# Kernel optimization log

Measured on AMD Instinct MI355X. Metric: run time of the kernel, lower is better.

The kernel has to match this reference:

```python
"""Hybrid diffusion / flow-matching backbone: 4 post-norm (DeepNorm) layers over latent tokens with an un-noised context prefix.

Each layer = [adaLN-modulated parallel token-mixer sub-layer] + [adaLN-modulated squared-ReLU MLP sub-layer].
The token-mixer sub-layer runs three branches on the same normalised, modulated input, all fed by ONE combined input projection:
  A: FNet-style Fourier mixing (real part of a 2-D DFT over (positions, group channels)) on 4 channel groups,
  B: multi-head latent attention (low-rank compressed KV, decoupled 2-D rotary key),
  C: grouped-query attention with per-head RMS-normalised q/k and 2-D axial rotary positions,
each projected to D_MODEL, merged with per-channel sigmoid gates (one per branch), then ONE output projection.
Context tokens share all weights, are modulated by c_ctx, and read only context tokens; latent queries attend in one
softmax to all latent keys plus all context keys.

Inputs: x (BATCH, SEQ, D_MODEL), c (BATCH, D_MODEL), ctx (BATCH, CTX_LEN, D_MODEL), c_ctx (D_MODEL,), per-layer weights
stacked on a leading DEPTH axis. Output: latent stream (BATCH, SEQ, D_MODEL).
"""
import jax, jax.numpy as jnp
from jax import lax

D_MODEL = 1024
BATCH = 8
SEQ = 2048
DEPTH = 4

CTX_LEN = 256
GRID_W = 64
Q_BLOCK = 128
ROPE_THETA = 10000.0
EPS = 1e-6

F_GROUPS = 4
F_GROUP_DIM = 128
F_WIDTH = F_GROUPS * F_GROUP_DIM
MLA_HEADS = 8
MLA_Q_RANK = 256
MLA_KV_RANK = 256
MLA_NOPE_DIM = 64
MLA_ROPE_DIM = 32
MLA_QK_DIM = MLA_NOPE_DIM + MLA_ROPE_DIM
MLA_V_DIM = 64
MLA_WIDTH = MLA_HEADS * MLA_V_DIM
GQA_HEADS = 8
GQA_KV_HEADS = 2
GQA_GROUP = GQA_HEADS // GQA_KV_HEADS
GQA_HEAD_DIM = 64
GQA_WIDTH = GQA_HEADS * GQA_HEAD_DIM
GQA_KV_WIDTH = GQA_KV_HEADS * GQA_HEAD_DIM

N_BRANCHES = 3
D_FF = 4 * D_MODEL
N_MOD = 6

KV_COLS = MLA_KV_RANK + MLA_ROPE_DIM + 2 * GQA_KV_WIDTH
KV_SPLITS = (MLA_KV_RANK, MLA_KV_RANK + MLA_ROPE_DIM, MLA_KV_RANK + MLA_ROPE_DIM + GQA_KV_WIDTH)
REST_SPLITS = (F_WIDTH, F_WIDTH + MLA_Q_RANK, F_WIDTH + MLA_Q_RANK + GQA_WIDTH)
IN_COLS = KV_COLS + F_WIDTH + MLA_Q_RANK + GQA_WIDTH + N_BRANCHES * D_MODEL


def layer_norm(x, g=None, b=None):
    xf = x.astype(jnp.float32)
    mu = xf.mean(-1, keepdims=True)
    var = jnp.square(xf - mu).mean(-1, keepdims=True)
    y = (xf - mu) * lax.rsqrt(var + EPS)
    if g is not None:
        y = y * g.astype(jnp.float32) + b.astype(jnp.float32)
    return y.astype(x.dtype)


def rms_norm(x, g):
    xf = x.astype(jnp.float32)
    y = xf * lax.rsqrt(jnp.square(xf).mean(-1, keepdims=True) + EPS)
    return (y * g.astype(jnp.float32)).astype(x.dtype)


def modulate(x, shift, scale):
    return layer_norm(x) * (1 + scale) + shift


def rope_angles(rows, cols, d_rot):
    n = d_rot // 4
    freqs = ROPE_THETA ** (-jnp.arange(n, dtype=jnp.float32) / n)
    ang = jnp.concatenate([rows[:, None] * freqs, cols[:, None] * freqs], axis=-1)
    return jnp.cos(ang), jnp.sin(ang)


def apply_rope(x, cos, sin):
    x1, x2 = jnp.split(x, 2, axis=-1)
    cos = cos[:, None, :].astype(x.dtype)
    sin = sin[:, None, :].astype(x.dtype)
    return jnp.concatenate([x1 * cos - x2 * sin, x1 * sin + x2 * cos], axis=-1)


def attend(q, k, v):
    """Bidirectional softmax attention swept in Q_BLOCK-query blocks.
    q: (B, S, Hkv, G, dk) pre-scaled; k: (B, T, Hkv, dk); v: (B, T, Hkv, dv) -> (B, S, Hkv*G*dv)."""
    B, S, Hk, G, dk = q.shape
    nb = S // Q_BLOCK
    qb = jnp.moveaxis(q.reshape(B, nb, Q_BLOCK, Hk, G, dk), 1, 0)

    def block(qi):
        s = jnp.einsum("bqkgd,btkd->bkgqt", qi, k).astype(jnp.float32)
        w = jax.nn.softmax(s, axis=-1).astype(v.dtype)
        return jnp.einsum("bkgqt,btkd->bqkgd", w, v)

    o = lax.map(block, qb)
    return jnp.moveaxis(o, 0, 1).reshape(B, S, Hk * G * v.shape[-1])


def fourier_mix(u):
    B, S, _ = u.shape
    ug = u.reshape(B, S, F_GROUPS, F_GROUP_DIM).astype(jnp.float32)
    f = jnp.fft.fft2(ug, axes=(1, 3), norm="ortho").real
    return f.reshape(B, S, F_WIDTH).astype(u.dtype)


def kv_parts(p, lw, rope):
    """Keys/values of the two attention branches from the key/value columns of the combined projection."""
    B, T, _ = p.shape
    c_kv, k_r, k_g, v_g = jnp.split(p[..., :KV_COLS], KV_SPLITS, axis=-1)
    c_kv = rms_norm(c_kv, lw["mla_kv_g"])
    k_nope = (c_kv @ lw["w_uk"]).reshape(B, T, MLA_HEADS, MLA_NOPE_DIM)
    v_m = (c_kv @ lw["w_uv"]).reshape(B, T, MLA_HEADS, MLA_V_DIM)
    k_r = k_r[:, :, None, :]
    k_g = rms_norm(k_g.reshape(B, T, GQA_KV_HEADS, GQA_HEAD_DIM), lw["gqa_k_g"])
    v_g = v_g.reshape(B, T, GQA_KV_HEADS, GQA_HEAD_DIM)
    if rope is not None:
        k_r = apply_rope(k_r, *rope[0])
        k_g = apply_rope(k_g, *rope[1])
    k_m = jnp.concatenate([k_nope, jnp.broadcast_to(k_r, (B, T, MLA_HEADS, MLA_ROPE_DIM))], axis=-1)
    return (k_m, v_m, k_g, v_g)


def mixer(p, kv, lw, rope):
    """Parallel gated token-mixer branches; p: combined projection (B, S, IN_COLS)."""
    B, S, _ = p.shape
    k_m, v_m, k_g, v_g = kv
    f_in, c_q, q_g, gate_logits = jnp.split(p[..., KV_COLS:], REST_SPLITS, axis=-1)
    y_f = fourier_mix(f_in) @ lw["w_fo"]
    q_m = (rms_norm(c_q, lw["mla_q_g"]) @ lw["w_uq"]).reshape(B, S, MLA_HEADS, MLA_QK_DIM)
    q_nope, q_rope = jnp.split(q_m, [MLA_NOPE_DIM], axis=-1)
    q_g = rms_norm(q_g.reshape(B, S, GQA_HEADS, GQA_HEAD_DIM), lw["gqa_q_g"])
    if rope is not None:
        q_rope = apply_rope(q_rope, *rope[0])
        q_g = apply_rope(q_g, *rope[1])
    q_m = jnp.concatenate([q_nope, q_rope], axis=-1)[:, :, :, None, :] * (MLA_QK_DIM ** -0.5)
    y_m = attend(q_m, k_m, v_m) @ lw["w_mo"]
    q_g = q_g.reshape(B, S, GQA_KV_HEADS, GQA_GROUP, GQA_HEAD_DIM) * (GQA_HEAD_DIM ** -0.5)
    y_g = attend(q_g, k_g, v_g) @ lw["w_go"]
    g_f, g_m, g_g = jnp.split(jax.nn.sigmoid(gate_logits + lw["b_gate"]), N_BRANCHES, axis=-1)
    return (g_f * y_f + g_m * y_m + g_g * y_g) @ lw["w_o"]


def sq_relu_mlp(h, lw):
    return jnp.square(jax.nn.relu(h @ lw["w1"])) @ lw["w2"]


def setup_inputs(seed: int = 0) -> dict:
    key = jax.random.key(seed)
    ks = iter(jax.random.split(key, 32))

    def nrm(shape, scale):
        return jax.random.normal(next(ks), shape, jnp.float32) * scale

    def gain(shape):
        return 1.0 + nrm(shape, 0.02)

    L, D = DEPTH, D_MODEL
    beta = (8.0 * DEPTH) ** -0.25
    return {
        "x": nrm((BATCH, SEQ, D), 1.0),
        "c": nrm((BATCH, D), 1.0),
        "ctx": nrm((BATCH, CTX_LEN, D), 1.0),
        "c_ctx": nrm((D,), 1.0),
        "w_ada": nrm((L, D, N_MOD * D), 0.5 * D ** -0.5),
        "b_ada": nrm((L, N_MOD * D), 0.01),
        "w_in": nrm((L, D, IN_COLS), D ** -0.5),
        "b_gate": nrm((L, N_BRANCHES * D), 0.01),
        "mla_q_g": gain((L, MLA_Q_RANK)),
        "mla_kv_g": gain((L, MLA_KV_RANK)),
        "w_uq": nrm((L, MLA_Q_RANK, MLA_HEADS * MLA_QK_DIM), MLA_Q_RANK ** -0.5),
        "w_uk": nrm((L, MLA_KV_RANK, MLA_HEADS * MLA_NOPE_DIM), MLA_KV_RANK ** -0.5),
        "w_uv": nrm((L, MLA_KV_RANK, MLA_HEADS * MLA_V_DIM), MLA_KV_RANK ** -0.5),
        "gqa_q_g": gain((L, GQA_HEAD_DIM)),
        "gqa_k_g": gain((L, GQA_HEAD_DIM)),
        "w_fo": nrm((L, F_WIDTH, D), F_WIDTH ** -0.5),
        "w_mo": nrm((L, MLA_WIDTH, D), MLA_WIDTH ** -0.5),
        "w_go": nrm((L, GQA_WIDTH, D), GQA_WIDTH ** -0.5),
        "w_o": nrm((L, D, D), beta * D ** -0.5),
        "ln1_g": gain((L, D)),
        "ln1_b": nrm((L, D), 0.02),
        "w1": nrm((L, D, D_FF), D ** -0.5),
        "w2": nrm((L, D_FF, D), beta * D_FF ** -0.5),
        "ln2_g": gain((L, D)),
        "ln2_b": nrm((L, D), 0.02),
    }


def reference(x, c, ctx, c_ctx, w_ada, b_ada, w_in, b_gate, mla_q_g, mla_kv_g, w_uq, w_uk, w_uv,
              gqa_q_g, gqa_k_g, w_fo, w_mo, w_go, w_o, ln1_g, ln1_b, w1, w2, ln2_g, ln2_b):
    B, S, D = x.shape
    ROWS = S // GRID_W
    rows = jnp.repeat(jnp.arange(ROWS), GRID_W).astype(jnp.float32)
    cols = jnp.tile(jnp.arange(GRID_W), ROWS).astype(jnp.float32)
    rope = (rope_angles(rows, cols, MLA_ROPE_DIM), rope_angles(rows, cols, GQA_HEAD_DIM))
    alpha = (2.0 * DEPTH) ** 0.25
    xc = ctx
    for l in range(DEPTH):
        last = l == DEPTH - 1
        lw = {
            "w_in": w_in[l], "b_gate": b_gate[l], "mla_q_g": mla_q_g[l], "mla_kv_g": mla_kv_g[l],
            "w_uq": w_uq[l], "w_uk": w_uk[l], "w_uv": w_uv[l], "gqa_q_g": gqa_q_g[l],
            "gqa_k_g": gqa_k_g[l], "w_fo": w_fo[l], "w_mo": w_mo[l], "w_go": w_go[l], "w_o": w_o[l],
            "w1": w1[l], "w2": w2[l],
        }
        mod_x = (jax.nn.silu(c) @ w_ada[l] + b_ada[l])[:, None, :]
        mod_c = (jax.nn.silu(c_ctx) @ w_ada[l] + b_ada[l])[None, None, :]
        sh1, sc1, g1, sh2, sc2, g2 = jnp.split(mod_x, N_MOD, axis=-1)
        csh1, csc1, cg1, csh2, csc2, cg2 = jnp.split(mod_c, N_MOD, axis=-1)

        h_x = modulate(x, sh1, sc1)
        h_c = modulate(xc, csh1, csc1)
        p_x = h_x @ lw["w_in"]
        p_c = h_c @ (lw["w_in"][:, :KV_COLS] if last else lw["w_in"])
        kv_c = kv_parts(p_c, lw, None)
        kv_x = kv_parts(p_x, lw, rope)
        kv_all = (
            jnp.concatenate([kv_c[0], kv_x[0]], axis=1),
            jnp.concatenate([kv_c[1], kv_x[1]], axis=1),
            jnp.concatenate([kv_c[2], kv_x[2]], axis=1),
            jnp.concatenate([kv_c[3], kv_x[3]], axis=1),
        )
        mix_x = mixer(p_x, kv_all, lw, rope)
        x = layer_norm(alpha * x + g1 * mix_x, ln1_g[l], ln1_b[l])
        x = layer_norm(alpha * x + g2 * sq_relu_mlp(modulate(x, sh2, sc2), lw), ln2_g[l], ln2_b[l])

        if not last:
            mix_c = mixer(p_c, kv_c, lw, None)
            xc = layer_norm(alpha * xc + cg1 * mix_c, ln1_g[l], ln1_b[l])
            xc = layer_norm(alpha * xc + cg2 * sq_relu_mlp(modulate(xc, csh2, csc2), lw), ln2_g[l], ln2_b[l])
    return x
```

## Files before the change

### kernel.hip

```cpp
#include <hip/hip_runtime.h>
#include <hip/hip_cooperative_groups.h>
#include <cstdio>
#include <cstdint>
namespace cg = cooperative_groups;

#define LAS __attribute__((address_space(3)))
#define DI __device__ __forceinline__
typedef unsigned short bf16_t;
typedef short bf16x8 __attribute__((ext_vector_type(8)));
typedef short s16x4 __attribute__((ext_vector_type(4)));
typedef float f32x2 __attribute__((ext_vector_type(2)));
typedef float f32x4 __attribute__((ext_vector_type(4)));
typedef float f32x16 __attribute__((ext_vector_type(16)));
typedef unsigned u32x4 __attribute__((ext_vector_type(4)));
typedef unsigned u32x2 __attribute__((ext_vector_type(2)));
typedef __bf16 bf16x2_t __attribute__((ext_vector_type(2)));

#ifndef MK_ONE_LAUNCH
#define MK_ONE_LAUNCH 1
#endif
#ifndef OPQ_MASK
#if MK_ONE_LAUNCH
#define OPQ_MASK 7
#else
#define OPQ_MASK 0
#endif
#endif

constexpr int D = 1024, NB = 8, SEQ = 2048, CTXL = 256, NL = 4;
constexpr int ML = NB * SEQ, MC = NB * CTXL, MT = ML + MC;
constexpr int DFF = 4096, INC = 4896;
constexpr float EPS = 1e-6f;
constexpr float ALPHA = 1.6817928305074290f;
constexpr float QS_MLA = (float)(0.10206207261596575 * 1.4426950408889634);
constexpr float QS_GQA = (float)(0.125 * 1.4426950408889634);
constexpr int NIN = 4352;

constexpr size_t MiB = 1u << 20;
constexpr size_t WS_CTL = 0, CTL_BYTES = 65536;
constexpr size_t WS_MOD = 1 * MiB;
constexpr size_t WS_ROPEM = 2 * MiB;
constexpr size_t WS_ROPEG = 2 * MiB + 262144;
constexpr size_t WS_SSKV = 3 * MiB, WS_SSQ = 3 * MiB + 524288;
constexpr size_t WS_DFTMC = 4 * MiB;
constexpr size_t WS_DFTM = 5 * MiB;
constexpr size_t WS_W = 21 * MiB;
constexpr size_t W_IN = 0, W_KR = 8 * MiB + 524288, W_T = 9 * MiB, W_UKV = 11 * MiB, W_UQ = 11 * MiB + 524288, W_FO = 12 * MiB, W_MO = 13 * MiB,
                 W_GO = 14 * MiB, W_O = 15 * MiB, W_1 = 17 * MiB, W_2 = 25 * MiB;
constexpr size_t WS_XC = 54 * MiB;
constexpr size_t WS_HB = 62 * MiB;
constexpr size_t WS_CKV = 98 * MiB, WS_CQ = 107 * MiB, WS_KG = 116 * MiB, WS_VG = 120 * MiB + 524288, WS_QG = 125 * MiB, WS_KR = 143 * MiB;
constexpr size_t WS_KN = 145 * MiB, WS_VM = 163 * MiB, WS_QM = 181 * MiB;
constexpr size_t WS_F = 208 * MiB, WS_AM = 226 * MiB;
constexpr size_t WS_GATE = 244 * MiB, WS_TF = 352 * MiB, WS_TFC = 384 * MiB, WS_U = 244 * MiB;
constexpr size_t WS_END = 388 * MiB;

constexpr int LDS_BYTES = 147456, RING_BYTES = 131072, MISC_OFF = RING_BYTES + 320;

struct Params {
    const float* in[25];
    float* out;
    unsigned char* ws;
    int ph_lo, ph_hi;
};
enum { I_X = 0, I_C, I_CTX, I_CCTX, I_WADA, I_BADA, I_WIN, I_BGATE, I_MQG, I_MKVG, I_WUQ, I_WUK, I_WUV, I_GQG, I_GKG, I_WFO, I_WMO, I_WGO, I_WO,
       I_LN1G, I_LN1B, I_W1, I_W2, I_LN2G, I_LN2B };

DI unsigned pk2(float lo, float hi) { f32x2 v = {lo, hi}; bf16x2_t b = __builtin_convertvector(v, bf16x2_t); return __builtin_bit_cast(unsigned, b); }
DI u32x4 pk8(const f32x4& a, const f32x4& b) { u32x4 w; w.x = pk2(a[0], a[1]); w.y = pk2(a[2], a[3]); w.z = pk2(b[0], b[1]); w.w = pk2(b[2], b[3]); return w; }
DI float bf2f(unsigned short h) { return __uint_as_float((unsigned)h << 16); }
DI void unpk8(const u32x4& w, float* f) {
    f[0] = __uint_as_float(w.x << 16); f[1] = __uint_as_float(w.x & 0xffff0000u); f[2] = __uint_as_float(w.y << 16); f[3] = __uint_as_float(w.y & 0xffff0000u);
    f[4] = __uint_as_float(w.z << 16); f[5] = __uint_as_float(w.z & 0xffff0000u); f[6] = __uint_as_float(w.w << 16); f[7] = __uint_as_float(w.w & 0xffff0000u);
}
DI float shx(float v, int m, int lane) { return __int_as_float(__builtin_amdgcn_ds_bpermute((lane ^ m) << 2, __float_as_int(v))); }
DI float wave_sum(float v, int lane) {
#pragma unroll
    for (int o = 1; o < 64; o <<= 1) v += shx(v, o, lane);
    return v;
}

#define XB_TMO      128
#define XB_XCNT(j)  (256  + 64 * (j))
#define XB_XSUB(j)  (1280 + 64 * (j))
#define XB_XGEN(j)  (2304 + 64 * (j))
#define XB_TOP      3328
#define XB_TOPGEN   3392
#define XB_SPIN_CAP (1u << 22)
DI unsigned xb_ld(unsigned* p)              { return __hip_atomic_load(p, __ATOMIC_RELAXED, __HIP_MEMORY_SCOPE_AGENT); }
DI unsigned xb_add(unsigned* p, unsigned v) { return __hip_atomic_fetch_add(p, v, __ATOMIC_RELAXED, __HIP_MEMORY_SCOPE_AGENT); }
DI unsigned xb_xcc_id() { return (unsigned)__builtin_amdgcn_s_getreg((3 << 11) | 20) & 0xFu; }
#define XB_SPIN(cond, bar) do { unsigned _sp = 0; while (cond) { __builtin_amdgcn_s_sleep(1); \
    if ((++_sp & 255u) == 0u) { if (xb_ld(&(bar)[XB_TMO])) break; if (_sp > XB_SPIN_CAP) { atomicAdd(&(bar)[XB_TMO], 1u); break; } } } } while (0)
struct XcdBarrier { unsigned* bar; unsigned x; volatile LAS unsigned* st; };
DI XcdBarrier xcd_barrier_post(unsigned* bar, volatile LAS unsigned* st) {
    XcdBarrier b; b.bar = bar; b.x = xb_xcc_id(); b.st = st;
    if (threadIdx.x == 0) (void)xb_add(&bar[XB_XCNT(b.x)], 1u);
// ... 310 lines not shown
                const f32x4 x1 = acc[ai][bj][m][0] * rstd, x2 = acc[ai][bj][m][1] * rstd;
                f32x4 a = x1, b = x2;
                if (ropet) { a = x1 * cs - x2 * sn; b = x1 * sn + x2 * cs; }
                *(u32x4*)(dst + (size_t)r * ld + colv[bj]) = pk8(a, b);
            }
            ROW_FENCE;
        }
    }
};

struct EpiDft {
    bf16_t* dst; int zrows, ld;
    DI void operator()(Acc& acc, const Unit& u, int wr, int wc, int fr, int fq) const {
        FOR_AI_M { const int r = u.z * zrows + u.pm * 256 + EPI_ROWS(ai, m);
#pragma unroll
            for (int bj = 0; bj < 2; ++bj) *(u32x4*)(dst + (size_t)r * ld + u.pn * 256 + EPI_COL8(bj)) = pk8(acc[ai][bj][m][0], acc[ai][bj][m][1]); }
    }
};

struct EpiG3 {
    const Frame& F;
    DI void operator()(Acc& acc, const Unit& u, int wr, int wc, int fr, int fq) const {
        const bf16_t* gate = (const bf16_t*)(F.ws + WS_GATE); bf16_t* Y = (bf16_t*)(F.ws + WS_HB);
        const int row0 = u.pm * 256, col0 = u.pn * 256;
        const int s1 = u.seg < 2 ? u.seg + 1 : u.seg;
#pragma unroll
        for (int aim = 0; aim < 4; ++aim) { const int ai = aim >> 1, mb = (aim & 1) * 2;
            u32x4 ga[4][2], gb[4][2];
#pragma unroll
            for (int m = mb; m < mb + 2; ++m)
#pragma unroll
                for (int bj = 0; bj < 2; ++bj) { const size_t o = (size_t)(row0 + EPI_ROWS(ai, m)) * 3072 + col0 + EPI_COL8(bj);
                    ga[m][bj] = *(const u32x4*)(gate + o + u.seg * 1024); if (u.seg < 2) gb[m][bj] = *(const u32x4*)(gate + o + s1 * 1024); }
#pragma unroll
            for (int m = mb; m < mb + 2; ++m) { const int r = row0 + EPI_ROWS(ai, m);
#pragma unroll
                for (int bj = 0; bj < 2; ++bj) {
                    float g0[8]; unpk8(ga[m][bj], g0);
                    if (u.seg < 2) { float g1[8]; unpk8(gb[m][bj], g1);
#pragma unroll
                        for (int e = 0; e < 8; ++e) g0[e] = g0[e] * __builtin_amdgcn_rcpf(fmaxf(g1[e], 1e-20f)); }
#pragma unroll
                    for (int e = 0; e < 4; ++e) { acc[ai][bj][m][0][e] *= g0[e]; acc[ai][bj][m][1][e] *= g0[4 + e]; }
                    if (u.seg == 2) *(u32x4*)(Y + (size_t)r * 1024 + col0 + EPI_COL8(bj)) = pk8(acc[ai][bj][m][0], acc[ai][bj][m][1]);
                }
            }
            ROW_FENCE;
        }
    }
};

struct EpiRes {
    const Frame& F; int which; bool from_input;
    DI void operator()(Acc& acc, const Unit& u, int wr, int wc, int fr, int fq) const {
        const int row0 = u.pm * 256, col0 = u.pn * 256;
        const float* g = modp(F, F.l, modrow_of_tile(row0), which) + col0;
        f32x4 gv[2][2];
#pragma unroll
        for (int bj = 0; bj < 2; ++bj) { gv[bj][0] = *(const f32x4*)(g + EPI_COL8(bj)); gv[bj][1] = *(const f32x4*)(g + EPI_COL8(bj) + 4); }
        const float* xib = (from_input ? xin_ptr(F, row0) : xrow_ptr(F, row0)) + col0; float* xob = xrow_ptr(F, row0) + col0;
#pragma unroll
        for (int aim = 0; aim < 4; ++aim) { const int ai = aim >> 1, mb = (aim & 1) * 2;
            f32x4 xa[4][2][2];
#pragma unroll
            for (int m = mb; m < mb + 2; ++m)
#pragma unroll
                for (int bj = 0; bj < 2; ++bj) { const float* p = xib + (size_t)EPI_ROWS(ai, m) * D + EPI_COL8(bj); xa[m][bj][0] = *(const f32x4*)p; xa[m][bj][1] = *(const f32x4*)(p + 4); }
#pragma unroll
            for (int m = mb; m < mb + 2; ++m)
#pragma unroll
                for (int bj = 0; bj < 2; ++bj) { float* p = xob + (size_t)EPI_ROWS(ai, m) * D + EPI_COL8(bj);
                    *(f32x4*)p = xa[m][bj][0] * ALPHA + gv[bj][0] * acc[ai][bj][m][0]; *(f32x4*)(p + 4) = xa[m][bj][1] * ALPHA + gv[bj][1] * acc[ai][bj][m][1]; }
            ROW_FENCE;
        }
    }
};

struct EpiSlab {
    float* slab;
    DI void operator()(Acc& acc, const Unit& u, int wr, int wc, int fr, int fq) const {
        FOR_AI_M { const int r = u.z * MC + u.pm * 256 + EPI_ROWS(ai, m);
#pragma unroll
            for (int bj = 0; bj < 2; ++bj) { float* o = slab + (size_t)r * 1024 + u.pn * 256 + EPI_COL8(bj);
                *(f32x4*)o = acc[ai][bj][m][0]; *(f32x4*)(o + 4) = acc[ai][bj][m][1]; } }
    }
};

struct EpiW1 {
    const Frame& F;
    DI void operator()(Acc& acc, const Unit& u, int wr, int wc, int fr, int fq) const {
        bf16_t* U = (bf16_t*)(F.ws + WS_U);
        FOR_AI_M { const int r = u.pm * 256 + EPI_ROWS(ai, m);
#pragma unroll
            for (int bj = 0; bj < 2; ++bj) { f32x4 a = acc[ai][bj][m][0], b = acc[ai][bj][m][1];
#pragma unroll
                for (int e = 0; e < 4; ++e) { const float x = fmaxf(a[e], 0.f), y = fmaxf(b[e], 0.f); a[e] = x * x; b[e] = y * y; }
                *(u32x4*)(U + (size_t)r * DFF + u.pn * 256 + EPI_COL8(bj)) = pk8(a, b); } }
    }
};

#define MFMA32(a, b, c) __builtin_amdgcn_mfma_f32_32x32x16_bf16((a), (b), (c), 0, 0, 0)
constexpr int ATT_BUF = 22528;
constexpr int ATT_KR = 9216, ATT_V = 14336;
template <int KIND>
DI void attn_unit(const Frame& F, int qrow0, int head, int ctx_row0, int lat_row0, int ntiles) {
    constexpr int ND = KIND == 0 ? 6 : 4;
    unsigned char* ws = F.ws; LAS unsigned char* lds = F.lds;
    int tid_ = F.tid; asm volatile("" : "+v"(tid_));
    const int tid = tid_ & 511, lane = tid & 63, w = __builtin_amdgcn_readfirstlane(tid >> 6), r32 = lane & 31, h5 = lane >> 5;
    const bf16_t *Kp, *Vp, *Qp; bf16_t* Op; int ldk, ldq, ldo;
    if (KIND == 0) { Kp = (const bf16_t*)(ws + WS_KN) + head * 64; Vp = (const bf16_t*)(ws + WS_VM) + head * 64; ldk = 512; Qp = (const bf16_t*)(ws + WS_QM) + head * 96; ldq = 768;
                     Op = (bf16_t*)(ws + WS_AM) + head * 64; ldo = 512; }
    else { Kp = (const bf16_t*)(ws + WS_KG) + (head >> 2) * 64; Vp = (const bf16_t*)(ws + WS_VG) + (head >> 2) * 64; ldk = 128; Qp = (const bf16_t*)(ws + WS_QG) + head * 64; ldq = 512;
           Op = (bf16_t*)(ws + WS_QG) + head * 64; ldo = 512; }
    const bf16_t* Krp = (const bf16_t*)(ws + WS_KR);
    bf16x8 qf[ND];
    { const bf16_t* qr = Qp + (size_t)(qrow0 + 32 * w + r32) * ldq + 8 * h5;
#pragma unroll
      for (int ds = 0; ds < ND; ++ds) qf[ds] = *(const bf16x8*)(qr + 16 * ds); }
    const int skey = tid >> 3, sch = tid & 7;
    const int skey_r = (tid & 255) >> 2, sch_r = tid & 3;
    const unsigned kdst = skey * 144 + sch * 16;
    const unsigned vdst = ATT_V + (sch >> 2) * 4096 + skey * 64 + (sch & 3) * 16;
    const unsigned rdst = ATT_KR + skey_r * 80 + sch_r * 16;
    u32x4 kreg, vreg, rreg;
#define ATT_KEYROW(t) ((t) < 4 ? ctx_row0 + 64 * (t) : lat_row0 + 64 * ((t) - 4))
// ... 80 lines not shown
    {
        float mx = fmaxf(s0[0], s1[0]);
#pragma unroll
        for (int i = 1; i < 16; ++i) mx = fmaxf(mx, fmaxf(s0[i], s1[i]));
        { auto rr = __builtin_amdgcn_permlane32_swap(__float_as_uint(mx), __float_as_uint(mx), false, false); mx = fmaxf(__uint_as_float(rr[0]), __uint_as_float(rr[1])); }
        mref = mx;
#pragma unroll
        for (int i = 0; i < 16; ++i) { s0[i] -= mx; s1[i] -= mx; }
    }
    for (int t2 = 0; t2 < ntiles; t2 += 2) {
        { const int t = t2; ATT_BODY(t, kreg, vreg, rreg, kreg2, vreg2, rreg2, s0, s1, n0, n1); }
        { const int t = t2 + 1; ATT_BODY(t, kreg2, vreg2, rreg2, kreg, vreg, rreg, n0, n1, s0, s1); }
    }
    { auto rr = __builtin_amdgcn_permlane32_swap(__float_as_uint(lsum), __float_as_uint(lsum), false, false); lsum = __uint_as_float(rr[0]) + __uint_as_float(rr[1]); }
    const float inv = 1.f / lsum;
    {
        LAS unsigned char* stg = lds + 49152 + w * 4608;
        LAS unsigned char* mine = stg + r32 * 144 + 8 * h5;
#pragma unroll
        for (int g = 0; g < 4; ++g) {
            u32x2 a, b;
            a.x = pk2(o0[4 * g] * inv, o0[4 * g + 1] * inv); a.y = pk2(o0[4 * g + 2] * inv, o0[4 * g + 3] * inv);
            b.x = pk2(o1[4 * g] * inv, o1[4 * g + 1] * inv); b.y = pk2(o1[4 * g + 2] * inv, o1[4 * g + 3] * inv);
            *(LAS u32x2*)(mine + 16 * g) = a; *(LAS u32x2*)(mine + 64 + 16 * g) = b;
        }
        asm volatile("s_waitcnt lgkmcnt(0)" ::: "memory");
        bf16_t* ob = Op + (size_t)(qrow0 + 32 * w) * ldo;
#pragma unroll
        for (int it = 0; it < 4; ++it) { const int row = it * 8 + (lane >> 3), ch = lane & 7;
            const u32x4 v = *(const LAS u32x4*)(stg + row * 144 + ch * 16);
            *(u32x4*)(ob + (size_t)row * ldo + ch * 8) = v; }
    }
#undef ATT_LOADK
#undef ATT_LOADV
#undef ATT_STOREK
#undef ATT_STOREV
#undef ATT_KFRAG
#undef ATT_BODY
#undef ATT_LOADK2
#undef ATT_LOADV2
#undef ATT_STOREK2
#undef ATT_STOREV2
#undef ATT_QKM
#undef ATT_VFRAG
#undef ATT_KEYROW
#undef ATT_LOAD
#undef ATT_STORE
}

DI void wave_sum2(float& a, float& b, int lane) {
#pragma unroll
    for (int o = 1; o < 64; o <<= 1) { const float ta = shx(a, o, lane), tb = shx(b, o, lane); a += ta; b += tb; }
}
DI void ln_row_v(const Frame& F, f32x4 (&v)[4], float* xout, const float* g, const float* b, const float* sh, const float* sc, bf16_t* hout, const float* slab, const float* gres) {
    if (slab) {
#pragma unroll
        for (int j = 0; j < 4; ++j) { f32x4 a = ((const f32x4*)slab)[F.lane + 64 * j];
#pragma unroll
            for (int z = 1; z < 8; ++z) a += ((const f32x4*)(slab + (size_t)z * MC * 1024))[F.lane + 64 * j];
            v[j] = v[j] * ALPHA + ((const f32x4*)gres)[F.lane + 64 * j] * a; }
    }
    if (g) {
        float s = 0.f, s2 = 0.f;
#pragma unroll
        for (int j = 0; j < 4; ++j) { s += (v[j][0] + v[j][1]) + (v[j][2] + v[j][3]); s2 += (v[j][0] * v[j][0] + v[j][1] * v[j][1]) + (v[j][2] * v[j][2] + v[j][3] * v[j][3]); }
        wave_sum2(s, s2, F.lane);
        const float mean = s * (1.f / D); const float rstd = 1.f / sqrtf(fmaxf(s2 * (1.f / D) - mean * mean, 0.f) + EPS);
#pragma unroll
        for (int j = 0; j < 4; ++j) { const f32x4 gg = ((const f32x4*)g)[F.lane + 64 * j], bb = ((const f32x4*)b)[F.lane + 64 * j];
            v[j] = (v[j] - mean) * rstd * gg + bb; ((f32x4*)xout)[F.lane + 64 * j] = v[j]; }
    }
    if (hout) {
        float s = 0.f, s2 = 0.f;
#pragma unroll
        for (int j = 0; j < 4; ++j) { s += (v[j][0] + v[j][1]) + (v[j][2] + v[j][3]); s2 += (v[j][0] * v[j][0] + v[j][1] * v[j][1]) + (v[j][2] * v[j][2] + v[j][3] * v[j][3]); }
        wave_sum2(s, s2, F.lane);
        const float mean = s * (1.f / D); const float rstd = 1.f / sqrtf(fmaxf(s2 * (1.f / D) - mean * mean, 0.f) + EPS);
#pragma unroll
        for (int j = 0; j < 4; ++j) { const f32x4 hh = ((const f32x4*)sh)[F.lane + 64 * j], cc = ((const f32x4*)sc)[F.lane + 64 * j];
            const f32x4 o = (v[j] - mean) * rstd * (cc + 1.f) + hh; u32x2 wv; wv.x = pk2(o[0], o[1]); wv.y = pk2(o[2], o[3]);
            ((u32x2*)hout)[F.lane + 64 * j] = wv; }
    }
}
DI void ln_load(const Frame& F, const float* xin, f32x4 (&v)[4]) {
    const f32x4* xr = (const f32x4*)xin + F.lane;
#pragma unroll
    for (int j = 0; j < 4; ++j) v[j] = xr[64 * j];
}
DI void ln_row(const Frame& F, const float* xin, float* xout, const float* g, const float* b, const float* sh, const float* sc, bf16_t* hout, const float* slab = nullptr, const float* gres = nullptr) {
    f32x4 v[4]; ln_load(F, xin, v);
    ln_row_v(F, v, xout, g, b, sh, sc, hout, slab, gres);
}

DI int srcmap(int kind, int n) {
    switch (kind) {
    case 0: {
        if (n < 256) return n;
        if (n < 512) return 1056 + (n - 256);
        if (n < 768) { const int c = n - 512, slot = (c & 127) >> 5, d = 32 * (c >> 7) + (c & 31); return slot < 2 ? 288 + slot * 64 + d : 416 + (slot - 2) * 64 + d; }
        if (n < 1280) { const int t = (n - 768) >> 8, c = (n - 768) & 255, slot = (c & 127) >> 5, d = 32 * (c >> 7) + (c & 31); return 1312 + (4 * t + slot) * 64 + d; }
        return 1824 + (n - 1280); }
    case 1: { const int half = (n & 7) >> 2, i = 4 * (n >> 3) + (n & 3); return 256 + half * 16 + i; }
    case 2: {
        if (n < 512) return (n >> 6) * 96 + (n & 63);
        const int c = n - 512, hd = c >> 5, j = c & 31, half = (j & 7) >> 2, i = 4 * (j >> 3) + (j & 3); return hd * 96 + 64 + half * 16 + i; }
    default: return n;
    }
}
DI void conv_item(const float* W, int K, int ld, int kind, const float* gain, bf16_t* WT, int item, int nblk, LAS float* scr, int lane) {
    const int kb = item / nblk, nb = item % nblk, k0 = 64 * kb, n0 = 32 * nb;
    const int sc_ = srcmap(kind, n0 + (lane & 31));
    float wv[32];
#pragma unroll
    for (int i = 0; i < 32; ++i) wv[i] = W[(size_t)(k0 + 2 * i + (lane >> 5)) * ld + sc_];
    if (gain) {
#pragma unroll
        for (int i = 0; i < 32; ++i) wv[i] *= gain[k0 + 2 * i + (lane >> 5)];
    }
#pragma unroll
    for (int i = 0; i < 32; ++i) scr[(2 * i + (lane >> 5)) * 33 + (lane & 31)] = wv[i];
    asm volatile("s_waitcnt lgkmcnt(0)" ::: "memory");
    const int c = lane & 7;
#pragma unroll
// ... 82 lines not shown
                acc[i] = sacc; }
            const int row = row0 + r32;
            f32x16 oth;
#pragma unroll
            for (int i = 0; i < 16; ++i) oth[i] = shx(acc[i], 32, F.lane);
            u32x2 wv[4];
#pragma unroll
            for (int g = 0; g < 4; ++g) { float o[4];
#pragma unroll
                for (int e = 0; e < 4; ++e) { const int i = 4 * g + e; float x1 = h5 ? oth[i] : acc[i], x2 = h5 ? acc[i] : oth[i]; float cs = 1.f, sn = 0.f;
                    if (row < ML) { cs = rm[(size_t)(row & 2047) * 32 + i]; sn = rm[(size_t)(row & 2047) * 32 + 16 + i]; }
                    o[e] = h5 ? (x1 * sn + x2 * cs) : (x1 * cs - x2 * sn); }
                wv[g].x = pk2(o[0], o[1]); wv[g].y = pk2(o[2], o[3]); }
#pragma unroll
            for (int g = 0; g < 4; ++g) *(u32x2*)(KR + (size_t)row * 32 + 8 * g + 4 * h5) = wv[g];
        }
    }
    __syncthreads();
}

DI void prologue_a(const Frame& F) {
    unsigned char* ws = F.ws;
    convert_weights<0, 5>(F, 0, F.vcu, F.G);
    fold_fourier(F, 0, F.bid, F.G);
    { const int gt = F.bid * 512 + F.tid, NT = F.G * 512;
      float* rm = (float*)(ws + WS_ROPEM); float* rg = (float*)(ws + WS_ROPEG);
      for (int e = gt; e < 2048 * 16; e += NT) { const int pos = e >> 4, i = e & 15; const float fr_ = powf(10000.f, -(float)(i & 7) / 8.f); const float p_ = (i < 8) ? (float)(pos >> 6) : (float)(pos & 63);
          float sn, cs; sincosf(p_ * fr_, &sn, &cs); rm[pos * 32 + i] = cs; rm[pos * 32 + 16 + i] = sn; }
      for (int e = gt; e < 2048 * 32; e += NT) { const int pos = e >> 5, i = e & 31; const float fr_ = powf(10000.f, -(float)(i & 15) / 16.f); const float p_ = (i < 16) ? (float)(pos >> 6) : (float)(pos & 63);
          float sn, cs; sincosf(p_ * fr_, &sn, &cs); rg[pos * 64 + i] = cs; rg[pos * 64 + 32 + i] = sn; }
      bf16_t* dm = (bf16_t*)(ws + WS_DFTM);
      for (int e = gt; e < 2048 * 1024; e += NT) { const int k = e >> 10, j2 = (e & 1023) * 2; unsigned wv[2];
#pragma unroll
          for (int q = 0; q < 2; ++q) { const int j = j2 + q * 2048; float v0, v1; { const int jj = j & 2047; const float a0 = (float)((k * jj) & 2047) * (1.f / 1024.f), a1 = (float)((k * (jj + 1)) & 2047) * (1.f / 1024.f);
              if (j < 2048) { v0 = cospif(a0); v1 = cospif(a1); } else { v0 = -sinpif(a0); v1 = -sinpif(a1); } }
              wv[q] = pk2(v0 * (1.f / 512.f), v1 * (1.f / 512.f)); }
          *(unsigned*)(dm + (size_t)k * 4096 + j2) = wv[0]; *(unsigned*)(dm + (size_t)k * 4096 + 2048 + j2) = wv[1]; }
      bf16_t* dc = (bf16_t*)(ws + WS_DFTMC); const float sc = 0.005524271728019903f;
      for (int e = gt; e < 256 * 512; e += NT) { const int k = e >> 9, j = e & 511, jj = j & 255; const float a0 = (float)((k * jj) & 255) * (1.f / 128.f);
          const float v = (j < 256) ? cospif(a0) : -sinpif(a0); dc[e] = (unsigned short)(pk2(v * sc, 0.f) & 0xffffu); }
    }
    { __syncthreads();
      LAS float* sl = (LAS float*)F.lds;
      LAS float* red = (LAS float*)(F.lds + 36864);
      for (int e = F.tid; e < 9 * 1024; e += 512) { const int r = e >> 10, k = e & 1023; const float c = r < 8 ? pin(F, I_C)[r * 1024 + k] : pin(F, I_CCTX)[k]; sl[e] = c / (1.f + __expf(-c)); }
      __syncthreads();
      const int col = F.tid & 63, kg = F.tid >> 6;
      for (int item = F.bid; item < 4 * 96; item += F.G) {
          const int l = item / 96, cb = (item % 96) * 64;
          const float* wa = pin(F, I_WADA) + (size_t)l * 1024 * 6144 + cb + col;
          float a[9];
#pragma unroll
          for (int r = 0; r < 9; ++r) a[r] = 0.f;
          for (int k0 = kg * 128; k0 < kg * 128 + 128; k0 += 32) { float wv[32];
#pragma unroll
              for (int q = 0; q < 32; ++q) wv[q] = wa[(size_t)(k0 + q) * 6144];
#pragma unroll
              for (int q = 0; q < 32; ++q)
#pragma unroll
                  for (int r = 0; r < 9; ++r) a[r] += sl[r * 1024 + k0 + q] * wv[q]; }
#pragma unroll
          for (int r = 0; r < 9; ++r) red[(kg * 9 + r) * 64 + col] = a[r];
          __syncthreads();
          for (int e = F.tid; e < 9 * 64; e += 512) { const int r = e >> 6, c2 = e & 63; float s = pin(F, I_BADA)[l * 6144 + cb + c2];
#pragma unroll
              for (int q = 0; q < 8; ++q) s += red[(q * 9 + r) * 64 + c2];
              ((float*)(ws + WS_MOD))[(size_t)(l * 9 + r) * 6144 + cb + c2] = s; }
          __syncthreads();
      }
    }
}
DI void prologue_b(const Frame& F) {
    const int gw = F.vcu * 8 + F.wave, NGW = F.G * 8;
    bf16_t* H = (bf16_t*)(F.ws + WS_HB);
    f32x4 vc[4], vn[4];
    if (gw < MT) ln_load(F, gw < ML ? pin(F, I_X) + (size_t)gw * D : pin(F, I_CTX) + (size_t)(gw - ML) * D, vc);
    for (int row = gw; row < MT; row += NGW) {
        const int nr = row + NGW;
        if (nr < MT) ln_load(F, nr < ML ? pin(F, I_X) + (size_t)nr * D : pin(F, I_CTX) + (size_t)(nr - ML) * D, vn);
        const int mr = row < ML ? (row >> 11) : 8;
        ln_row_v(F, vc, nullptr, nullptr, nullptr, modp(F, 0, mr, 0), modp(F, 0, mr, 1), H + (size_t)row * D, nullptr, nullptr);
#pragma unroll
        for (int j = 0; j < 4; ++j) vc[j] = vn[j];
    }
}
DI void ln_phase(const Frame& F, int which) {
    const int gw = F.vcu * 8 + F.wave, NGW = F.G * 8; const int l = F.l;
    const int nrows = (l == NL - 1) ? ML : MT;
    bf16_t* H = (bf16_t*)(F.ws + WS_HB);
    const float* g = pin(F, which == 0 ? I_LN1G : I_LN2G) + l * 1024; const float* b = pin(F, which == 0 ? I_LN1B : I_LN2B) + l * 1024;
    const bool wh = !(which == 1 && l == NL - 1);
    f32x4 vc[4], vn[4];
    if (gw < nrows) ln_load(F, xrow_ptr(F, gw), vc);
    for (int row = gw; row < nrows; row += NGW) {
        if (row + NGW < nrows) ln_load(F, xrow_ptr(F, row + NGW), vn);
        const int mr = row < ML ? (row >> 11) : 8;
        const float* sh = which == 0 ? modp(F, l, mr, 3) : modp(F, l + 1 < NL ? l + 1 : l, mr, 0);
        const float* sc = which == 0 ? modp(F, l, mr, 4) : modp(F, l + 1 < NL ? l + 1 : l, mr, 1);
        const bool sl = (which == 1 && row >= ML);
        ln_row_v(F, vc, xrow_ptr(F, row), g, b, sh, sc, wh ? H + (size_t)row * D : nullptr, sl ? (const float*)(F.ws + WS_KN) + (size_t)(row - ML) * 1024 : nullptr, modp(F, l, mr, 5));
#pragma unroll
        for (int j = 0; j < 4; ++j) vc[j] = vn[j];
    }
}

DI void phase_g1(const Frame& F) {
    const unsigned char* W = F.ws + WS_W; const char* H = (const char*)(F.ws + WS_HB);
    pg8::Sched2 S; S.tileBytes = 256L * 1024 * 2; S.G = F.G; S.c = F.bid;
    S.j0 = pg8::JobD{H, (const char*)(W + W_IN), MT / 256, NIN / 256, 1, 0, 0};
    S.j1 = pg8::JobD{(const char*)(W + W_T), H, 4, MT / 256, 1, 0, 0};
    S.n0 = (MT / 256) * (NIN / 256); S.total = S.n0 + 4 * (MT / 256);
    krope_phase(F, F.bid, F.G);
    EpiG1 E{F};
    pg8::gemm_phase(F.lds, 1024, S, E, F.tid);
}
DI void phase_g2(const Frame& F) {
    const unsigned char* W = F.ws + WS_W;
    pg8::Sched2 S; S.tileBytes = 256L * 256 * 2; S.G = F.G; S.c = F.bid;
    S.j0 = pg8::JobD{(const char*)(F.ws + WS_CKV), (const char*)(W + W_UKV), MT / 256, 4, 1, 0, 0};
    S.j1 = pg8::JobD{(const char*)(F.ws + WS_CQ), (const char*)(W + W_UQ), MT / 256, 3, 1, 0, 0};
    S.n0 = (MT / 256) * 4; S.total = S.n0 + (MT / 256) * 3;
    EpiG2 E{F};
    pg8::gemm_phase(F.lds, 256, S, E, F.tid);
}
DI void phase_att(const Frame& F) {
    const bool lastl = (F.l == NL - 1);
    const int nun = (!lastl && F.vcu < 128) ? 5 : 4;
#pragma unroll 1
    for (int i = 0; i < nun; ++i) {
        int kind, b, h, q0, nt;
        if (i < 4) { const int idx = (i >> 1) * 256 + F.vcu; kind = i & 1; b = idx >> 6; h = (idx >> 3) & 7; q0 = b * SEQ + (idx & 7) * 256; nt = 36; }
        else { const int idx = F.vcu >> 1; kind = F.vcu & 1; b = idx >> 3; h = idx & 7; q0 = ML + b * CTXL; nt = 4; }
        if (kind == 0) attn_unit<0>(F, q0, h, ML + b * CTXL, b * SEQ, nt);
        else attn_unit<1>(F, q0, h, ML + b * CTXL, b * SEQ, nt);
    }
    __syncthreads();
#ifndef NO_DFT
    {
        pg8::Sched2 S; S.tileBytes = 256L * 4096 * 2; S.G = F.G; S.c = (F.bid + 128) & 255;
        S.j0 = pg8::JobD{(const char*)(F.ws + WS_DFTM), (const char*)(F.ws + WS_TF), 8, 2, 8, 0, 1024L * 2048 * 2}; S.j1 = S.j0;
        S.n0 = 128; S.total = 128;
        EpiDft E{(bf16_t*)(F.ws + WS_F), 2048, 512};
        pg8::gemm_phase(F.lds, 4096, S, E, F.tid);
#ifdef PROBE_DFT
        pg8::gemm_phase(F.lds, 4096, S, E, F.tid);
#endif
    }
    if (!lastl) {
        pg8::Sched2 S; S.tileBytes = 256L * 512 * 2; S.G = F.G; S.c = F.bid;
        S.j0 = pg8::JobD{(const char*)(F.ws + WS_DFTMC), (const char*)(F.ws + WS_TFC), 1, 2, 8, 0, 1024L * 256 * 2}; S.j1 = S.j0;
        S.n0 = 16; S.total = 16;
        EpiDft E{(bf16_t*)(F.ws + WS_F) + (size_t)ML * 512, 256, 512};
        pg8::gemm_phase(F.lds, 512, S, E, F.tid);
    }
#endif
    if (F.bid < 128) {
        __syncthreads();
        const int cr = (F.bid & 7) * 16 + (F.bid >> 3);
        convert_weights<5, 11>(F, F.l, cr, 128);
    }
}
DI void phase_g3(const Frame& F) {
    const unsigned char* W = F.ws + WS_W; const int nM = (F.l == NL - 1 ? ML : MT) / 256;
    pg8::Sched3 S; S.tileBytes = 256L * 512 * 2; S.G = F.G; S.c = F.bid; S.ntiles = nM * 4;
    S.j = pg8::JobD{(const char*)(F.ws + WS_F), (const char*)(W + W_FO), nM, 4, 1, 0, 0};
    S.A1 = (const char*)(F.ws + WS_AM); S.B1 = (const char*)(W + W_MO); S.A2 = (const char*)(F.ws + WS_QG); S.B2 = (const char*)(W + W_GO);
    EpiG3 E{F};
    pg8::gemm_phase(F.lds, 512, S, E, F.tid);
    if (F.l + 1 < NL && F.bid >= 32) {
        __syncthreads();
        convert_weights<0, 5>(F, F.l + 1, F.bid - 32, F.G - 32); fold_fourier(F, F.l + 1, F.bid - 32, F.G - 32);
    }
}
DI void phase_g4(const Frame& F) {
    const unsigned char* W = F.ws + WS_W; const int nM = (F.l == NL - 1 ? ML : MT) / 256;
    pg8::Sched2 S; S.tileBytes = 256L * 1024 * 2; S.G = F.G; S.c = F.bid;
    S.j0 = pg8::JobD{(const char*)(F.ws + WS_HB), (const char*)(W + W_O), nM, 4, 1, 0, 0}; S.j1 = S.j0; S.n0 = nM * 4; S.total = S.n0;
    EpiRes E{F, 2, true};
    pg8::gemm_phase(F.lds, 1024, S, E, F.tid);
}
DI void phase_g5(const Frame& F) {
    const unsigned char* W = F.ws + WS_W; const int nM = (F.l == NL - 1 ? ML : MT) / 256;
    pg8::Sched2 S; S.tileBytes = 256L * 1024 * 2; S.G = F.G; S.c = F.bid;
    S.j0 = pg8::JobD{(const char*)(F.ws + WS_HB), (const char*)(W + W_1), nM, 16, 1, 0, 0}; S.j1 = S.j0; S.n0 = nM * 16; S.total = S.n0;
    EpiW1 E{F};
    pg8::gemm_phase(F.lds, 1024, S, E, F.tid);
#ifdef PROBE_G5
    pg8::gemm_phase(F.lds, 1024, S, E, F.tid);
#endif
}
DI void phase_g6(const Frame& F) {
    const unsigned char* W = F.ws + WS_W;
    {
        pg8::Sched2 S; S.tileBytes = 256L * 4096 * 2; S.G = F.G; S.c = F.bid;
        S.j0 = pg8::JobD{(const char*)(F.ws + WS_U), (const char*)(W + W_2), ML / 256, 4, 1, 0, 0}; S.j1 = S.j0; S.n0 = (ML / 256) * 4; S.total = S.n0;
        EpiRes E{F, 5, false};
        pg8::gemm_phase(F.lds, 4096, S, E, F.tid);
    }
    if (F.l < NL - 1) {
        pg8::Sched2 S; S.tileBytes = 256L * 4096 * 2; S.G = F.G; S.c = F.bid;
        S.j0 = pg8::JobD{(const char*)(F.ws + WS_U) + (size_t)ML * 4096 * 2, (const char*)(W + W_2), MC / 256, 4, 8, 512 * 2, 512 * 2}; S.j1 = S.j0; S.n0 = (MC / 256) * 4 * 8; S.total = S.n0;
        EpiSlab E{(float*)(F.ws + WS_KN)};
        pg8::gemm_phase<4096>(F.lds, 512, S, E, F.tid);
    }
}

constexpr int N_PHASES = 2 + 9 * NL;
template <int ONLY>
__global__ void __launch_bounds__(512, 2) fwd_kernel(Params prm) {
    extern __shared__ __attribute__((aligned(16))) unsigned char lds_raw[];
    Frame F;
    F.P = &prm; F.ws = prm.ws; F.lds = (LAS unsigned char*)lds_raw;
    F.tid = threadIdx.x; F.lane = F.tid & 63; F.wave = __builtin_amdgcn_readfirstlane(F.tid >> 6);
    F.G = gridDim.x; F.bid = blockIdx.x; F.vcu = (F.G % 8 == 0) ? (F.bid % 8) * (F.G / 8) + F.bid / 8 : F.bid; F.l = 0;
    volatile LAS unsigned* MISC = (volatile LAS unsigned*)(F.lds + MISC_OFF);
    for (int u = F.tid; u < (LDS_BYTES - RING_BYTES) / 4; u += 512) ((LAS unsigned*)(F.lds + RING_BYTES))[u] = 0u;
    __syncthreads();
#if MK_ONE_LAUNCH
    const int lo = 0, hi = N_PHASES;
#else
    const int lo = prm.ph_lo, hi = prm.ph_hi;
#endif
    XcdBarrier bar; bar.bar = (unsigned*)(F.ws + WS_CTL) + 4096; bar.x = 0; bar.st = nullptr;
    if (hi - lo > 1) {
        bar = xcd_barrier_post((unsigned*)(F.ws + WS_CTL) + 4096, MISC + 8);
        cg::this_grid().sync();
        if (threadIdx.x == 0) { unsigned nloc, nx; xcd_barrier_complete(bar.bar, bar.x, nloc, nx); bar.st[0] = nloc; bar.st[1] = nx; }
        __syncthreads();
    }
    const int wave_s = __builtin_amdgcn_readfirstlane(threadIdx.x >> 6);
    for (int ph = lo; ph < hi; ++ph) {
        { int lane_; asm volatile("v_mbcnt_lo_u32_b32 %0, -1, 0\n\tv_mbcnt_hi_u32_b32 %0, -1, %0" : "=v"(lane_));
          int z_ = 0, b_ = blockIdx.x, g_ = gridDim.x, t_ = wave_s * 64 + lane_;
#if (OPQ_MASK & 1)
          asm volatile("" : "+s"(z_));
#endif
#if (OPQ_MASK & 2)
          asm volatile("" : "+s"(b_), "+s"(g_));
#endif
#if (OPQ_MASK & 4)
          asm volatile("" : "+v"(t_));
#endif
          F.ws = prm.ws + z_; F.zo = z_;
          b_ &= 1023; g_ &= 1023; F.bid = b_; F.G = g_; F.vcu = (g_ % 8 == 0) ? (b_ % 8) * (g_ / 8) + b_ / 8 : b_; F.tid = t_ & 511; F.lane = t_ & 63; F.wave = __builtin_amdgcn_readfirstlane((t_ & 511) >> 6); }
        if constexpr (ONLY >= 0) {
            F.l = ph < 2 ? 0 : (ph - 2) / 9;
            if constexpr (ONLY == 100) prologue_a(F);
            else if constexpr (ONLY == 101) prologue_b(F);
            else if constexpr (ONLY == 0) phase_g1(F);
// ... 88 lines not shown
```

Before: 4.916 ms.

## Defer LayerNorm apply into residual GEMM epilogues via stored row statistics

For latent rows, the LN phases now store only per-row mean/rstd instead of writing the normalized fp32 residual stream. The following residual GEMM epilogue (output projection and W2) re-applies the normalization with gamma/beta while adding the gated branch output. This removes one full fp32 write and re-read of the activation stream per LayerNorm. The change also shrinks a weight-folding inner loop from 32 to 16 per step and drops software prefetch in the first LN prologue, which adds risk of register or latency changes and more epilogue arithmetic.

```diff
diff --git a/kernel.hip b/kernel.hip
--- a/kernel.hip
+++ b/kernel.hip
@@ -43,6 +43,7 @@
 constexpr size_t WS_ROPEG = 2 * MiB + 262144;
 constexpr size_t WS_SSKV = 3 * MiB, WS_SSQ = 3 * MiB + 524288;
 constexpr size_t WS_DFTMC = 4 * MiB;
+constexpr size_t WS_ST1 = 4 * MiB + 524288, WS_ST2 = 4 * MiB + 786432;
 constexpr size_t WS_DFTM = 5 * MiB;
 constexpr size_t WS_W = 21 * MiB;
 constexpr size_t W_IN = 0, W_KR = 8 * MiB + 524288, W_T = 9 * MiB, W_UKV = 11 * MiB, W_UQ = 11 * MiB + 524288, W_FO = 12 * MiB, W_MO = 13 * MiB,
@@ -459,26 +460,46 @@
 
 struct EpiRes {
     const Frame& F; int which; bool from_input;
+    int lnmode;
     DI void operator()(Acc& acc, const Unit& u, int wr, int wc, int fr, int fq) const {
         const int row0 = u.pm * 256, col0 = u.pn * 256;
         const float* g = modp(F, F.l, modrow_of_tile(row0), which) + col0;
-        f32x4 gv[2][2];
-#pragma unroll
-        for (int bj = 0; bj < 2; ++bj) { gv[bj][0] = *(const f32x4*)(g + EPI_COL8(bj)); gv[bj][1] = *(const f32x4*)(g + EPI_COL8(bj) + 4); }
+        const bool ln = (lnmode != 0) && row0 < ML;
+        const float* st = (const float*)(F.ws + (lnmode == 1 ? WS_ST1 : WS_ST2));
+        const float* lg = lnmode == 1 ? pin(F, I_LN1G) + F.l * 1024 : pin(F, I_LN2G) + (F.l > 0 ? F.l - 1 : 0) * 1024;
+        const float* lb = lnmode == 1 ? pin(F, I_LN1B) + F.l * 1024 : pin(F, I_LN2B) + (F.l > 0 ? F.l - 1 : 0) * 1024;
+        {
+#pragma unroll
+            for (int bj = 0; bj < 2; ++bj) {
+                f32x4 gv0 = *(const f32x4*)(g + EPI_COL8(bj)), gv1 = *(const f32x4*)(g + EPI_COL8(bj) + 4);
+                f32x4 c0 = {0.f, 0.f, 0.f, 0.f}, c1 = {0.f, 0.f, 0.f, 0.f};
+                if (ln) { c0 = *(const f32x4*)(lb + col0 + EPI_COL8(bj)) * ALPHA; c1 = *(const f32x4*)(lb + col0 + EPI_COL8(bj) + 4) * ALPHA; }
+#pragma unroll
+                for (int ai = 0; ai < 2; ++ai)
+#pragma unroll
+                    for (int m = 0; m < 4; ++m) { acc[ai][bj][m][0] = acc[ai][bj][m][0] * gv0 + c0; acc[ai][bj][m][1] = acc[ai][bj][m][1] * gv1 + c1; }
+            }
+        }
+        f32x4 la[2][2];
+#pragma unroll
+        for (int bj = 0; bj < 2; ++bj) {
+#pragma unroll
+            for (int n = 0; n < 2; ++n) la[bj][n] = (f32x4){ALPHA, ALPHA, ALPHA, ALPHA};
+            if (ln) {
+#pragma unroll
+                for (int n = 0; n < 2; ++n) la[bj][n] = *(const f32x4*)(lg + col0 + EPI_COL8(bj) + 4 * n) * ALPHA; } }
         const float* xib = (from_input ? xin_ptr(F, row0) : xrow_ptr(F, row0)) + col0; float* xob = xrow_ptr(F, row0) + col0;
 #pragma unroll
-        for (int aim = 0; aim < 4; ++aim) { const int ai = aim >> 1, mb = (aim & 1) * 2;
-            f32x4 xa[4][2][2];
-#pragma unroll
-            for (int m = mb; m < mb + 2; ++m)
-#pragma unroll
-                for (int bj = 0; bj < 2; ++bj) { const float* p = xib + (size_t)EPI_ROWS(ai, m) * D + EPI_COL8(bj); xa[m][bj][0] = *(const f32x4*)p; xa[m][bj][1] = *(const f32x4*)(p + 4); }
-#pragma unroll
-            for (int m = mb; m < mb + 2; ++m)
-#pragma unroll
-                for (int bj = 0; bj < 2; ++bj) { float* p = xob + (size_t)EPI_ROWS(ai, m) * D + EPI_COL8(bj);
-                    *(f32x4*)p = xa[m][bj][0] * ALPHA + gv[bj][0] * acc[ai][bj][m][0]; *(f32x4*)(p + 4) = xa[m][bj][1] * ALPHA + gv[bj][1] * acc[ai][bj][m][1]; }
-            ROW_FENCE;
+        for (int aim = 0; aim < 8; ++aim) { const int ai = aim >> 2, m = aim & 3;
+            f32x4 xa[2][2]; f32x2 sv = {0.f, 1.f};
+            if (ln) sv = *(const f32x2*)(st + 2 * (size_t)(row0 + EPI_ROWS(ai, m)));
+#pragma unroll
+            for (int bj = 0; bj < 2; ++bj) { const float* p = xib + (size_t)EPI_ROWS(ai, m) * D + EPI_COL8(bj); xa[bj][0] = *(const f32x4*)p; xa[bj][1] = *(const f32x4*)(p + 4); }
+#pragma unroll
+            for (int bj = 0; bj < 2; ++bj) { float* p = xob + (size_t)EPI_ROWS(ai, m) * D + EPI_COL8(bj);
+                *(f32x4*)p = ((xa[bj][0] - sv[0]) * sv[1]) * la[bj][0] + acc[ai][bj][m][0];
+                *(f32x4*)(p + 4) = ((xa[bj][1] - sv[0]) * sv[1]) * la[bj][1] + acc[ai][bj][m][1]; }
+            if (m & 1) ROW_FENCE;
         }
     }
 };
@@ -665,7 +686,7 @@
 #pragma unroll
     for (int o = 1; o < 64; o <<= 1) { const float ta = shx(a, o, lane), tb = shx(b, o, lane); a += ta; b += tb; }
 }
-DI void ln_row_v(const Frame& F, f32x4 (&v)[4], float* xout, const float* g, const float* b, const float* sh, const float* sc, bf16_t* hout, const float* slab, const float* gres) {
+DI void ln_row_v(const Frame& F, f32x4 (&v)[4], float* xout, const float* g, const float* b, const float* sh, const float* sc, bf16_t* hout, const float* slab, const float* gres, float* stat = nullptr) {
     if (slab) {
 #pragma unroll
         for (int j = 0; j < 4; ++j) { f32x4 a = ((const f32x4*)slab)[F.lane + 64 * j];
@@ -679,9 +700,10 @@
         for (int j = 0; j < 4; ++j) { s += (v[j][0] + v[j][1]) + (v[j][2] + v[j][3]); s2 += (v[j][0] * v[j][0] + v[j][1] * v[j][1]) + (v[j][2] * v[j][2] + v[j][3] * v[j][3]); }
         wave_sum2(s, s2, F.lane);
         const float mean = s * (1.f / D); const float rstd = 1.f / sqrtf(fmaxf(s2 * (1.f / D) - mean * mean, 0.f) + EPS);
+        if (stat && F.lane == 0) { f32x2 sv = {mean, rstd}; *(f32x2*)stat = sv; }
 #pragma unroll
         for (int j = 0; j < 4; ++j) { const f32x4 gg = ((const f32x4*)g)[F.lane + 64 * j], bb = ((const f32x4*)b)[F.lane + 64 * j];
-            v[j] = (v[j] - mean) * rstd * gg + bb; ((f32x4*)xout)[F.lane + 64 * j] = v[j]; }
+            v[j] = (v[j] - mean) * rstd * gg + bb; if (xout) ((f32x4*)xout)[F.lane + 64 * j] = v[j]; }
     }
     if (hout) {
         float s = 0.f, s2 = 0.f;
@@ -870,11 +892,11 @@
           float a[9];
 #pragma unroll
           for (int r = 0; r < 9; ++r) a[r] = 0.f;
-          for (int k0 = kg * 128; k0 < kg * 128 + 128; k0 += 32) { float wv[32];
-#pragma unroll
-              for (int q = 0; q < 32; ++q) wv[q] = wa[(size_t)(k0 + q) * 6144];
-#pragma unroll
-              for (int q = 0; q < 32; ++q)
+          for (int k0 = kg * 128; k0 < kg * 128 + 128; k0 += 16) { float wv[16];
+#pragma unroll
+              for (int q = 0; q < 16; ++q) wv[q] = wa[(size_t)(k0 + q) * 6144];
+#pragma unroll
+              for (int q = 0; q < 16; ++q)
 #pragma unroll
                   for (int r = 0; r < 9; ++r) a[r] += sl[r * 1024 + k0 + q] * wv[q]; }
 #pragma unroll
@@ -891,15 +913,10 @@
 DI void prologue_b(const Frame& F) {
     const int gw = F.vcu * 8 + F.wave, NGW = F.G * 8;
     bf16_t* H = (bf16_t*)(F.ws + WS_HB);
-    f32x4 vc[4], vn[4];
-    if (gw < MT) ln_load(F, gw < ML ? pin(F, I_X) + (size_t)gw * D : pin(F, I_CTX) + (size_t)(gw - ML) * D, vc);
     for (int row = gw; row < MT; row += NGW) {
-        const int nr = row + NGW;
-        if (nr < MT) ln_load(F, nr < ML ? pin(F, I_X) + (size_t)nr * D : pin(F, I_CTX) + (size_t)(nr - ML) * D, vn);
         const int mr = row < ML ? (row >> 11) : 8;
-        ln_row_v(F, vc, nullptr, nullptr, nullptr, modp(F, 0, mr, 0), modp(F, 0, mr, 1), H + (size_t)row * D, nullptr, nullptr);
-#pragma unroll
-        for (int j = 0; j < 4; ++j) vc[j] = vn[j];
+        const float* xi = row < ML ? pin(F, I_X) + (size_t)row * D : pin(F, I_CTX) + (size_t)(row - ML) * D;
+        ln_row(F, xi, nullptr, nullptr, nullptr, modp(F, 0, mr, 0), modp(F, 0, mr, 1), H + (size_t)row * D);
     }
 }
 DI void ln_phase(const Frame& F, int which) {
@@ -916,7 +933,9 @@
         const float* sh = which == 0 ? modp(F, l, mr, 3) : modp(F, l + 1 < NL ? l + 1 : l, mr, 0);
         const float* sc = which == 0 ? modp(F, l, mr, 4) : modp(F, l + 1 < NL ? l + 1 : l, mr, 1);
         const bool sl = (which == 1 && row >= ML);
-        ln_row_v(F, vc, xrow_ptr(F, row), g, b, sh, sc, wh ? H + (size_t)row * D : nullptr, sl ? (const float*)(F.ws + WS_KN) + (size_t)(row - ML) * 1024 : nullptr, modp(F, l, mr, 5));
+        const bool st_only = row < ML && !(which == 1 && l == NL - 1);
+        float* stp = st_only ? (float*)(F.ws + (which == 0 ? WS_ST1 : WS_ST2)) + 2 * (size_t)row : nullptr;
+        ln_row_v(F, vc, st_only ? nullptr : xrow_ptr(F, row), g, b, sh, sc, wh ? H + (size_t)row * D : nullptr, sl ? (const float*)(F.ws + WS_KN) + (size_t)(row - ML) * 1024 : nullptr, modp(F, l, mr, 5), stp);
 #pragma unroll
         for (int j = 0; j < 4; ++j) vc[j] = vn[j];
     }
@@ -994,7 +1013,7 @@
     const unsigned char* W = F.ws + WS_W; const int nM = (F.l == NL - 1 ? ML : MT) / 256;
     pg8::Sched2 S; S.tileBytes = 256L * 1024 * 2; S.G = F.G; S.c = F.bid;
     S.j0 = pg8::JobD{(const char*)(F.ws + WS_HB), (const char*)(W + W_O), nM, 4, 1, 0, 0}; S.j1 = S.j0; S.n0 = nM * 4; S.total = S.n0;
-    EpiRes E{F, 2, true};
+    EpiRes E{F, 2, true, F.l > 0 ? 2 : 0};
     pg8::gemm_phase(F.lds, 1024, S, E, F.tid);
 }
 DI void phase_g5(const Frame& F) {
@@ -1012,7 +1031,7 @@
     {
         pg8::Sched2 S; S.tileBytes = 256L * 4096 * 2; S.G = F.G; S.c = F.bid;
         S.j0 = pg8::JobD{(const char*)(F.ws + WS_U), (const char*)(W + W_2), ML / 256, 4, 1, 0, 0}; S.j1 = S.j0; S.n0 = (ML / 256) * 4; S.total = S.n0;
-        EpiRes E{F, 5, false};
+        EpiRes E{F, 5, false, 1};
         pg8::gemm_phase(F.lds, 4096, S, E, F.tid);
     }
     if (F.l < NL - 1) {
```

After: 4.820 ms. No clear change (-2.0%).
